# Kernel tuning notes

Measured on AMD Instinct MI355X. Metric: run time of the kernel, lower is better.

Reference implementation:

```python
"""Hybrid bidirectional encoder trunk (one layer), applied with shared weights to two request batches.

Layer:  u = RMSNorm(x)
        z = u @ w_in   (one combined projection; columns split into
                        attention q|k|v for 3 dilated head groups, RG-LRU x-branch, RG-LRU gate branch,
                        attention merge gate, recurrent merge gate)
        A = dilated sliding-window attention (groups (128,1),(512,4),(2048,16); T5 relative bias;
            groups combined per head slot by their softmax denominators) -> @ w_attn_o (D_MODEL)
        R = centred width-4 depthwise conv -> bidirectional RG-LRU (separate gate/decay params per
            direction, directions summed) * gelu(gate branch) -> @ w_rnn_o (D_MODEL)
        x = x + (sigmoid(g_A) * A + sigmoid(g_R) * R) @ w_out
        x = x + squared-ReLU MLP(RMSNorm(x))
 final RMSNorm.
Inputs : x_prompt (BATCH, SEQ, D_MODEL), x_sample (DEC_BATCH, DEC_SEQ, D_MODEL), weights.
Outputs: (y_prompt (BATCH, SEQ, D_MODEL), y_sample (DEC_BATCH, DEC_SEQ, D_MODEL)).
"""
import math
import jax, jax.numpy as jnp
from jax import lax

D_MODEL = 2048
BATCH = 16
SEQ = 2048
DEPTH = 1
DEC_BATCH = 4
DEC_SEQ = 4096

HEAD_DIM = 128
HEADS_PER_GROUP = 4
DILATED_GROUPS = ((128, 1), (512, 4), (2048, 16))
N_GROUPS = len(DILATED_GROUPS)
N_ATTN_HEADS = N_GROUPS * HEADS_PER_GROUP
ATTN_W = N_ATTN_HEADS * HEAD_DIM
ATTN_OUT_W = HEADS_PER_GROUP * HEAD_DIM
NUM_BUCKETS = 32
REL_MAX_DIST = 1024
LRU_W = 1536
LRU_BLOCKS = 12
LRU_BLOCK_W = LRU_W // LRU_BLOCKS
LRU_C = 8.0
CONV_W = 4
D_FF = 4 * D_MODEL
NORM_EPS = 1e-6
NEG_INF = -1e30
D_IN = 3 * ATTN_W + 2 * LRU_W + 2 * D_MODEL
SPLIT_POINTS = (ATTN_W, 2 * ATTN_W, 3 * ATTN_W, 3 * ATTN_W + LRU_W,
                3 * ATTN_W + 2 * LRU_W, 3 * ATTN_W + 2 * LRU_W + D_MODEL)


def _rmsnorm(x, g):
    xf = x.astype(jnp.float32)
    y = xf * lax.rsqrt(jnp.mean(xf * xf, axis=-1, keepdims=True) + NORM_EPS)
    return (y * g.astype(jnp.float32)).astype(x.dtype)


def _t5_bucket(rel):
    """Bidirectional T5 bucket of signed token distance rel = key_pos - query_pos (int32)."""
    half = NUM_BUCKETS // 2
    max_exact = half // 2
    n = jnp.abs(rel)
    nf = jnp.maximum(n, 1).astype(jnp.float32)
    large = max_exact + (jnp.log(nf / max_exact) / math.log(REL_MAX_DIST / max_exact)
                         * (half - max_exact)).astype(jnp.int32)
    large = jnp.minimum(large, half - 1)
    return jnp.where(rel > 0, half, 0) + jnp.where(n < max_exact, n, large)


def _dilated_group(q, k, v, bias_tab, window, dil):
    """q,k,v: (B, S, H, hd); bias_tab: (NUM_BUCKETS, H).
    Each query attends to positions at offsets j*dil, |j| <= window/(2*dil).
    Returns normalised output (B, S, H, hd) f32 and log-denominator (B, S, H) f32."""
    B, S, H, hd = q.shape
    L = S // dil
    C = window // (2 * dil)
    N = B * dil

    def fold(t):
        return t.reshape(B, L, dil, H, hd).transpose(0, 2, 1, 3, 4).reshape(N, L, H, hd)

    q, k, v = fold(q), fold(k), fold(v)
    nb = -(-L // C)
    Lp = nb * C
    qb = jnp.pad(q, ((0, 0), (0, Lp - L), (0, 0), (0, 0))).reshape(N, nb, C, H, hd)

    def band(t):
        tp = jnp.pad(t, ((0, 0), (C, Lp - L + C), (0, 0), (0, 0))).reshape(N, nb + 2, C, H, hd)
        return jnp.concatenate([tp[:, :-2], tp[:, 1:-1], tp[:, 2:]], axis=2)

    kb, vb = band(k), band(v)
    s = jnp.einsum('nbqhd,nbkhd->nbhqk', qb, kb).astype(jnp.float32) * (HEAD_DIM ** -0.5)
    qi = jnp.arange(C, dtype=jnp.int32)[:, None]
    ki = jnp.arange(3 * C, dtype=jnp.int32)[None, :] - C
    rel = ki - qi
    key_idx = jnp.arange(nb, dtype=jnp.int32)[:, None, None] * C + ki[None]
    valid = (jnp.abs(rel) <= C)[None] & (key_idx >= 0) & (key_idx < L)
    bias = bias_tab.astype(jnp.float32)[_t5_bucket(rel * dil)].transpose(2, 0, 1)
    s = jnp.where(valid[None, :, None], s + bias[None, None], NEG_INF)
    m = jnp.max(s, axis=-1)
    p = jnp.exp(s - m[..., None])
    l = jnp.sum(p, axis=-1)
    o = jnp.einsum('nbhqk,nbkhd->nbqhd', p, vb.astype(jnp.float32))
    o = o / l.transpose(0, 1, 3, 2)[..., None]
    lse = (m + jnp.log(l)).transpose(0, 1, 3, 2)
    o = o.reshape(N, Lp, H, hd)[:, :L]
    lse = lse.reshape(N, Lp, H)[:, :L]
    o = o.reshape(B, dil, L, H, hd).transpose(0, 2, 1, 3, 4).reshape(B, S, H, hd)
    lse = lse.reshape(B, dil, L, H).transpose(0, 2, 1, 3).reshape(B, S, H)
    return o, lse


def _centred_conv(x, w, b):
    """Depthwise conv over sequence, taps at offsets -2..+1. x: (B,S,W), w: (CONV_W, W)."""
    S = x.shape[1]
    left = CONV_W // 2
    xp = jnp.pad(x, ((0, 0), (left, CONV_W - 1 - left), (0, 0)))
    y = b
    for t in range(CONV_W):
        y = y + xp[:, t:t + S] * w[t]
    return y


def _block_diag(x, w, b):
    B, S, _ = x.shape
    xb = x.reshape(B, S, LRU_BLOCKS, LRU_BLOCK_W)
    return jnp.einsum('bsni,nij->bsnj', xb, w.astype(jnp.float32)).reshape(B, S, LRU_W) + b.astype(jnp.float32)


def _lin_combine(e1, e2):
    a1, b1 = e1
    a2, b2 = e2
    return a1 * a2, a2 * b1 + b2


def _rglru(x, wa, ba, wx, bx, lam):
    """Forward-direction RG-LRU over axis 1. x: (B,S,LRU_W) f32."""
    r = jax.nn.sigmoid(_block_diag(x, wa, ba))
    i = jax.nn.sigmoid(_block_diag(x, wx, bx))
    log_a = -LRU_C * r * jax.nn.softplus(-lam.astype(jnp.float32))
    a = jnp.exp(log_a)
    u = jnp.sqrt(-jnp.expm1(2.0 * log_a)) * (i * x)
    _, h = lax.associative_scan(_lin_combine, (a, u), axis=1)
    return h


def _mixer(u, rel_bias, w_in, conv_w, conv_b, lru_wa, lru_ba, lru_wx, lru_bx, lru_lambda,
           w_attn_o, w_rnn_o, w_out):
    B, S, _ = u.shape
    z = u @ w_in
    q, k, v, rx, ry, g_attn, g_rnn = jnp.split(z, SPLIT_POINTS, axis=-1)
    q = q.reshape(B, S, N_ATTN_HEADS, HEAD_DIM)
    k = k.reshape(B, S, N_ATTN_HEADS, HEAD_DIM)
    v = v.reshape(B, S, N_ATTN_HEADS, HEAD_DIM)
    outs, lses = [], []
    for g, (window, dil) in enumerate(DILATED_GROUPS):
        hs = slice(g * HEADS_PER_GROUP, (g + 1) * HEADS_PER_GROUP)
        o, lse = _dilated_group(q[:, :, hs], k[:, :, hs], v[:, :, hs], rel_bias[:, hs], window, dil)
        outs.append(o)
        lses.append(lse)
    wts = jax.nn.softmax(jnp.stack(lses), axis=0)
    attn = jnp.sum(wts[..., None] * jnp.stack(outs), axis=0).reshape(B, S, ATTN_OUT_W).astype(u.dtype)

    xc = _centred_conv(rx.astype(jnp.float32), conv_w.astype(jnp.float32), conv_b.astype(jnp.float32))
    h_fwd = _rglru(xc, lru_wa[0], lru_ba[0], lru_wx[0], lru_bx[0], lru_lambda[0])
    h_bwd = jnp.flip(_rglru(jnp.flip(xc, axis=1), lru_wa[1], lru_ba[1], lru_wx[1], lru_bx[1],
                            lru_lambda[1]), axis=1)
    rnn = ((h_fwd + h_bwd) * jax.nn.gelu(ry.astype(jnp.float32))).astype(u.dtype)

    merged = jax.nn.sigmoid(g_attn) * (attn @ w_attn_o) + jax.nn.sigmoid(g_rnn) * (rnn @ w_rnn_o)
    return merged @ w_out


def _mlp(u, w1, w2):
    return jnp.square(jax.nn.relu(u @ w1)) @ w2


def setup_inputs(seed: int = 0) -> dict:
    key = jax.random.key(seed)
    ks = jax.random.split(key, 24)
    f32 = jnp.float32
    nrm = lambda k, shape, scale: jax.random.normal(k, shape, f32) * scale
    u = jax.random.uniform(ks[12], (DEPTH, 2, LRU_W), f32, minval=0.9, maxval=0.999)
    a0 = u ** (1.0 / LRU_C)
    lru_lambda = jnp.log(a0) - jnp.log1p(-a0)
    return {
        "x_prompt": nrm(ks[0], (BATCH, SEQ, D_MODEL), 1.0),
        "x_sample": nrm(ks[1], (DEC_BATCH, DEC_SEQ, D_MODEL), 1.0),
        "rel_bias": nrm(ks[2], (NUM_BUCKETS, N_ATTN_HEADS), 0.5),
        "norm_mix_g": 1.0 + nrm(ks[3], (DEPTH, D_MODEL), 0.05),
        "w_in": nrm(ks[4], (DEPTH, D_MODEL, D_IN), D_MODEL ** -0.5),
        "conv_w": nrm(ks[5], (DEPTH, CONV_W, LRU_W), 0.5),
        "conv_b": nrm(ks[6], (DEPTH, LRU_W), 0.05),
        "lru_wa": nrm(ks[7], (DEPTH, 2, LRU_BLOCKS, LRU_BLOCK_W, LRU_BLOCK_W), LRU_BLOCK_W ** -0.5),
        "lru_ba": nrm(ks[8], (DEPTH, 2, LRU_W), 0.1),
        "lru_wx": nrm(ks[9], (DEPTH, 2, LRU_BLOCKS, LRU_BLOCK_W, LRU_BLOCK_W), LRU_BLOCK_W ** -0.5),
        "lru_bx": nrm(ks[10], (DEPTH, 2, LRU_W), 0.1),
        "lru_lambda": lru_lambda,
        "w_attn_o": nrm(ks[13], (DEPTH, ATTN_OUT_W, D_MODEL), ATTN_OUT_W ** -0.5),
        "w_rnn_o": nrm(ks[14], (DEPTH, LRU_W, D_MODEL), LRU_W ** -0.5),
        "w_out": nrm(ks[15], (DEPTH, D_MODEL, D_MODEL), D_MODEL ** -0.5),
        "norm_mlp_g": 1.0 + nrm(ks[16], (DEPTH, D_MODEL), 0.05),
        "w_mlp_in": nrm(ks[17], (DEPTH, D_MODEL, D_FF), D_MODEL ** -0.5),
        "w_mlp_out": nrm(ks[18], (DEPTH, D_FF, D_MODEL), D_FF ** -0.5),
        "norm_final_g": 1.0 + nrm(ks[19], (D_MODEL,), 0.05),
    }


def reference(x_prompt, x_sample, rel_bias, norm_mix_g, w_in, conv_w, conv_b, lru_wa, lru_ba,
              lru_wx, lru_bx, lru_lambda, w_attn_o, w_rnn_o, w_out, norm_mlp_g, w_mlp_in,
              w_mlp_out, norm_final_g):
    def trunk(x):
        for l in range(DEPTH):
            x = x + _mixer(_rmsnorm(x, norm_mix_g[l]), rel_bias, w_in[l], conv_w[l], conv_b[l],
                           lru_wa[l], lru_ba[l], lru_wx[l], lru_bx[l], lru_lambda[l],
                           w_attn_o[l], w_rnn_o[l], w_out[l])
            x = x + _mlp(_rmsnorm(x, norm_mlp_g[l]), w_mlp_in[l], w_mlp_out[l])
        return _rmsnorm(x, norm_final_g)

    y_prompt = trunk(x_prompt)
    y_sample = trunk(x_sample)
    return (y_prompt, y_sample)
```

## Files before the change

### kernel.hip

```cpp
#include <hip/hip_runtime.h>
#include <hip/hip_cooperative_groups.h>
#include <cstdio>
#include <cstdint>
namespace cg = cooperative_groups;

#ifndef MK_MULTI
#define MK_MULTI 0
#endif

constexpr int DM = 2048, CH = 16384, NCH = 3;
constexpr int DIN = 11776;
constexpr int C_Q = 0, C_K = 1536, C_V = 3072, C_RX = 4608, C_RY = 6144, C_GA = 7680, C_GR = 9728;
constexpr int DFF = 8192, AW = 512, LW = 1536;
constexpr float NORM_EPS = 1e-6f;
constexpr float LOG2E = 1.4426950408889634f;
constexpr float QSCALE = 0.08838834764831845f * 1.4426950408889634f;

namespace pg8 {
#define PG8_LAS __attribute__((address_space(3)))
typedef unsigned short bf16_t;
typedef short bf16x8 __attribute__((ext_vector_type(8)));
typedef float f32x4 __attribute__((ext_vector_type(4)));
typedef unsigned u32x4 __attribute__((ext_vector_type(4)));
constexpr int BM = 256, BK = 64, HALF = 128, HTB = HALF * BK * 2  , STAGE_BYTES = 8 * HTB, NXCD = 8, WGM = 8;

__host__ __device__ __forceinline__ int lds_byte(int r, int c) { const int st = (r >> 4) * 2 + (c >> 5), rr = r & 15, cc = c & 31, ob = rr * 64 + cc * 2; return st * 1024 + (ob ^ (((ob >> 9) & 1) << 5)); }
__host__ __device__ __forceinline__ void stage_rc(int b, int& R, int& C) { const int st = b / 1024, sb = b % 1024, swz = sb ^ (((sb >> 9) & 1) << 5); R = (st >> 1) * 16 + swz / 64; C = (st & 1) * 32 + (swz % 64) / 2; }
__host__ __device__ __forceinline__ int perm32(int rho) { const int n = rho >> 4, i = rho & 15; return 8 * (i >> 2) + 4 * n + (i & 3); }

struct Unit { int pm, pn; };
struct Gemm { const bf16_t* A; const bf16_t* Bt; int M, N, K; };

struct StaticOrder {
    int nM, nN, nwg, G, c;
    __host__ __device__ void init(int M, int N, int G_, int c_) { nM = M / BM; nN = N / BM; nwg = nM * nN; G = G_; c = c_; }
    __host__ __device__ bool next(int i, Unit& u) const {
        const long L = (long)i * G + c; if (L >= nwg) return false;
        int wgid = (int)L; { const int q = nwg / NXCD, r = nwg % NXCD, xcd = wgid % NXCD, off = wgid / NXCD; wgid = (xcd < r ? xcd * (q + 1) : r * (q + 1) + (xcd - r) * q) + off; }
        const int nig = WGM * nN, gid = wgid / nig, fm = gid * WGM, gsz = (nM - fm) < WGM ? (nM - fm) : WGM;
        u.pm = fm + ((wgid % nig) % gsz); u.pn = (wgid % nig) / gsz; return true;
    }
    __device__ __forceinline__ void a_ready(const Unit&) const {}
    __device__ __forceinline__ void done(const Unit&) const {}
};

__device__ __forceinline__ unsigned cvt_pk_bf16(float lo, float hi) { unsigned r; asm volatile("v_cvt_pk_bf16_f32 %0, %1, %2" : "=v"(r) : "v"(lo), "v"(hi)); return r; }
typedef float f32x2 __attribute__((ext_vector_type(2)));
typedef unsigned u32x2 __attribute__((ext_vector_type(2)));
__device__ __forceinline__ float sigmoidf_fast(float x) { return __builtin_amdgcn_rcpf(1.0f + __builtin_amdgcn_exp2f(-1.4426950408889634f * x)); }
__device__ __forceinline__ float bf_lo(unsigned w) { return __uint_as_float(w << 16); }
__device__ __forceinline__ float bf_hi(unsigned w) { return __uint_as_float(w & 0xffff0000u); }

struct EpiZ {
    static constexpr bool PERM = true, AFTER_DRAIN = false;
    bf16_t* Z;
    __device__ __forceinline__ void operator()(const f32x4 (&acc)[2][2][4][2], const Unit& u, int wr, int wc, int fr, int fq) const {
        const int row0 = u.pm * BM + wr * 64 + fr, col0 = u.pn * BM + wc * 32 + 8 * fq;
        const int mode = u.pn < 6 ? 1 : (u.pn >= 30 ? 2 : 0);
#pragma unroll
        for (int ai = 0; ai < 2; ++ai)
#pragma unroll
            for (int m = 0; m < 4; ++m) { bf16_t* rowp = Z + (size_t)(row0 + ai * HALF + m * 16) * DIN + col0;
#pragma unroll
                for (int bj = 0; bj < 2; ++bj) { f32x4 v0 = acc[ai][bj][m][0], v1 = acc[ai][bj][m][1];
                    if (mode == 1) { v0 = v0 * QSCALE; v1 = v1 * QSCALE; }
                    else if (mode == 2) {
#pragma unroll
                        for (int e = 0; e < 4; ++e) { v0[e] = sigmoidf_fast(v0[e]); v1[e] = sigmoidf_fast(v1[e]); } }
                    u32x4 w; w.x = cvt_pk_bf16(v0[0], v0[1]); w.y = cvt_pk_bf16(v0[2], v0[3]); w.z = cvt_pk_bf16(v1[0], v1[1]); w.w = cvt_pk_bf16(v1[2], v1[3]);
                    *(u32x4*)(rowp + bj * HALF) = w; } }
    }
};
template <bool SECOND> struct EpiGate {
    static constexpr bool PERM = true, AFTER_DRAIN = false;
    const bf16_t* Zg; float* MG1; bf16_t* MG;
    __device__ __forceinline__ void operator()(const f32x4 (&acc)[2][2][4][2], const Unit& u, int wr, int wc, int fr, int fq) const {
        const int row0 = u.pm * BM + wr * 64 + fr, col0 = u.pn * BM + wc * 32 + 8 * fq;
#pragma unroll
        for (int ai = 0; ai < 2; ++ai)
#pragma unroll
            for (int m = 0; m < 4; ++m) { const size_t row = (size_t)(row0 + ai * HALF + m * 16);
#pragma unroll
                for (int bj = 0; bj < 2; ++bj) { const int col = col0 + bj * HALF;
                    const u32x4 gw = *(const u32x4*)(Zg + row * DIN + col);
                    f32x4 g0 = (f32x4){bf_lo(gw.x), bf_hi(gw.x), bf_lo(gw.y), bf_hi(gw.y)}, g1 = (f32x4){bf_lo(gw.z), bf_hi(gw.z), bf_lo(gw.w), bf_hi(gw.w)};
                    f32x4 v0 = acc[ai][bj][m][0] * g0, v1 = acc[ai][bj][m][1] * g1;
                    float* mp = MG1 + row * DM + col;
                    if (!SECOND) { *(f32x4*)mp = v0; *(f32x4*)(mp + 4) = v1; }
                    else { v0 = v0 + *(const f32x4*)mp; v1 = v1 + *(const f32x4*)(mp + 4);
                        u32x4 w; w.x = cvt_pk_bf16(v0[0], v0[1]); w.y = cvt_pk_bf16(v0[2], v0[3]); w.z = cvt_pk_bf16(v1[0], v1[1]); w.w = cvt_pk_bf16(v1[2], v1[3]);
                        *(u32x4*)(MG + row * DM + col) = w; } }
                asm volatile("" ::: "memory"); }
    }
};
template <bool WRITE_XN> struct EpiRes {
    static constexpr bool PERM = true, AFTER_DRAIN = false;
    const float* base; float* out; bf16_t* XN; float* SS;
    __device__ __forceinline__ void operator()(const f32x4 (&acc)[2][2][4][2], const Unit& u, int wr, int wc, int fr, int fq) const {
        const int row0 = u.pm * BM + wr * 64 + fr, col0 = u.pn * BM + wc * 32 + 8 * fq;
#pragma unroll
        for (int ai = 0; ai < 2; ++ai)
#pragma unroll
            for (int m = 0; m < 4; ++m) { const size_t row = (size_t)(row0 + ai * HALF + m * 16); float ss = 0.f;
#pragma unroll
                for (int bj = 0; bj < 2; ++bj) { const size_t off = row * DM + col0 + bj * HALF;
                    f32x4 v0 = acc[ai][bj][m][0] + *(const f32x4*)(base + off), v1 = acc[ai][bj][m][1] + *(const f32x4*)(base + off + 4);
                    *(f32x4*)(out + off) = v0; *(f32x4*)(out + off + 4) = v1;
                    ss += (v0[0] * v0[0] + v0[1] * v0[1]) + (v0[2] * v0[2] + v0[3] * v0[3]) + (v1[0] * v1[0] + v1[1] * v1[1]) + (v1[2] * v1[2] + v1[3] * v1[3]);
                    if (WRITE_XN) { u32x4 w; w.x = cvt_pk_bf16(v0[0], v0[1]); w.y = cvt_pk_bf16(v0[2], v0[3]); w.z = cvt_pk_bf16(v1[0], v1[1]); w.w = cvt_pk_bf16(v1[2], v1[3]);
                        *(u32x4*)(XN + off) = w; } }
                ss += __shfl_xor(ss, 16); ss += __shfl_xor(ss, 32);
                if (fq == 0) SS[row * 32 + u.pn * 4 + wc] = ss; }
    }
};
struct EpiMlpUp {
    static constexpr bool PERM = true, AFTER_DRAIN = false;
    const float* SS; bf16_t* H;
    __device__ __forceinline__ void operator()(const f32x4 (&acc)[2][2][4][2], const Unit& u, int wr, int wc, int fr, int fq) const {
        const int row0 = u.pm * BM + wr * 64 + fr, col0 = u.pn * BM + wc * 32 + 8 * fq;
#pragma unroll
        for (int ai = 0; ai < 2; ++ai)
#pragma unroll
            for (int m = 0; m < 4; ++m) { const size_t row = (size_t)(row0 + ai * HALF + m * 16);
                const f32x4* sp = (const f32x4*)(SS + row * 32); float s = 0.f;
#pragma unroll
                for (int i = 0; i < 8; ++i) { const f32x4 t = sp[i]; s += (t[0] + t[1]) + (t[2] + t[3]); }
                const float rstd = 1.0f / sqrtf(s * (1.0f / DM) + NORM_EPS);
#pragma unroll
                for (int bj = 0; bj < 2; ++bj) { f32x4 v0 = acc[ai][bj][m][0] * rstd, v1 = acc[ai][bj][m][1] * rstd;
#pragma unroll
                    for (int e = 0; e < 4; ++e) { const float a = fmaxf(v0[e], 0.f), b = fmaxf(v1[e], 0.f); v0[e] = a * a; v1[e] = b * b; }
                    u32x4 w; w.x = cvt_pk_bf16(v0[0], v0[1]); w.y = cvt_pk_bf16(v0[2], v0[3]); w.z = cvt_pk_bf16(v1[0], v1[1]); w.w = cvt_pk_bf16(v1[2], v1[3]);
                    *(u32x4*)(H + row * DFF + col0 + bj * HALF) = w; } }
    }
};

template <class Epi, class Sched, bool ALIGN_EPI = false, bool SP2 = false>
__device__ __forceinline__ void gemm_phase(PG8_LAS unsigned char* lds, const Gemm g, const Sched& S, const Epi& E) {
    int tid_ = threadIdx.x; asm volatile("" : "+v"(tid_));
    const int tid = tid_, wid = __builtin_amdgcn_readfirstlane(tid >> 6), lane = tid & 63, wr = wid >> 2, wc = wid & 3, fr = lane & 15, fq = lane >> 4;
    const int K = g.K, nt = K / BK;
    unsigned voffA[2], voffB[2];
#pragma unroll
    for (int i = 0; i < 2; ++i) { int R, C; stage_rc(tid * 16 + i * 8192, R, C); const int Rb = Epi::PERM ? ((R & ~31) + perm32(R & 31)) : R;
        voffA[i] = (unsigned)(R * K + C) * 2u; voffB[i] = (unsigned)(Rb * K + C) * 2u; }
    const size_t kstep = (size_t)(BK * 2);
    const size_t hstep = (size_t)HALF * K * 2;
    const size_t tstep = 2 * hstep;
    const unsigned ldsw = (unsigned)wid * 1024u;
    const int aoff = lds_byte(wr * 64 + fr, fq * 8), boff = lds_byte(wc * 32 + fr, fq * 8);
#define PG8_SA(b, h) (((b) * 2 + (h)) * HTB)
#define PG8_SB(b, h) ((4 + (b) * 2 + (h)) * HTB)
#define PG8_STAGE(bufoff, gbase, voff) do { _Pragma("unroll") for (int _i = 0; _i < 2; ++_i) \
        __builtin_amdgcn_global_load_lds((const unsigned*)((const char*)(gbase) + (voff)[_i]), (PG8_LAS unsigned*)(lds + (bufoff) + ldsw + _i * 8192), 16, 0, 0); } while (0)
#define PG8_LDA(dst, b, h) do { _Pragma("unroll") for (int m = 0; m < 4; ++m) _Pragma("unroll") for (int k = 0; k < 2; ++k) dst[m][k] = *(const PG8_LAS bf16x8*)(lds + PG8_SA(b, h) + aoff + m * 2048 + k * 1024); } while (0)
#define PG8_LDB(dst, b, h) do { _Pragma("unroll") for (int n = 0; n < 2; ++n) _Pragma("unroll") for (int k = 0; k < 2; ++k) dst[n][k] = *(const PG8_LAS bf16x8*)(lds + PG8_SB(b, h) + boff + n * 2048 + k * 1024); } while (0)
#define PG8_MMA(ai, bj, At, Bt) do { __builtin_amdgcn_s_setprio(1); _Pragma("unroll") for (int m = 0; m < 4; ++m) _Pragma("unroll") for (int n = 0; n < 2; ++n) _Pragma("unroll") for (int k = 0; k < 2; ++k) \
        acc[ai][bj][m][n] = __builtin_amdgcn_mfma_f32_16x16x32_bf16(Bt[n][k], At[m][k], acc[ai][bj][m][n], 0, 0, 0); __builtin_amdgcn_s_setprio(0); } while (0)
#define PG8_WAIT_V(n) asm volatile("s_waitcnt vmcnt(" #n ")" ::: "memory")
#define PG8_WAIT_L(n) asm volatile("s_waitcnt lgkmcnt(" #n ")" ::: "memory")
#define PG8_BAR __builtin_amdgcn_s_barrier()
#define PG8_SCHED __builtin_amdgcn_sched_barrier(0)
    Unit cur, nxt; int ui = 0;
// ... 100 lines not shown
constexpr size_t WS_W1 = 63 * MiB;
constexpr size_t WS_W2 = 95 * MiB;
constexpr size_t WS_WL = 127 * MiB;
constexpr size_t WS_SS = 129 * MiB;
constexpr size_t WS_LSUM = 131 * MiB;
constexpr size_t WS_LCAR = 137 * MiB;
constexpr size_t WS_LSE = 140 * MiB;
constexpr size_t WS_XN = 141 * MiB;
constexpr size_t WS_ATT = 205 * MiB;
constexpr size_t WS_RNN = 221 * MiB;
constexpr size_t WS_OG = 269 * MiB;
constexpr size_t WS_MG = 317 * MiB;
constexpr size_t WS_MG1 = 381 * MiB;
constexpr size_t WS_Z = 509 * MiB;
constexpr size_t WS_END = 877 * MiB;

constexpr int LDS_BYTES = 131072 + 1024;
constexpr int NPH = 9;
constexpr int NPHASES = 1 + NCH * NPH;

#define LAS __attribute__((address_space(3)))
typedef unsigned short bf16_t;
typedef short bf16x8 __attribute__((ext_vector_type(8)));
typedef short s16x4 __attribute__((ext_vector_type(4)));
typedef float f32x4 __attribute__((ext_vector_type(4)));
typedef unsigned u32x4 __attribute__((ext_vector_type(4)));
typedef unsigned u32x2 __attribute__((ext_vector_type(2)));
#define LDS_WAIT() asm volatile("s_waitcnt lgkmcnt(0)" ::: "memory")

__device__ __forceinline__ unsigned pk2(float lo, float hi) { return pg8::cvt_pk_bf16(lo, hi); }
__device__ __forceinline__ float bflo(unsigned w) { return __uint_as_float(w << 16); }
__device__ __forceinline__ float bfhi(unsigned w) { return __uint_as_float(w & 0xffff0000u); }
__device__ __forceinline__ float wave_sum(float v) {
#pragma unroll
    for (int o = 1; o < 64; o <<= 1) v += __shfl_xor(v, o);
    return v;
}
__device__ __forceinline__ float fast_sigmoid(float x) { return __builtin_amdgcn_rcpf(1.0f + __builtin_amdgcn_exp2f(-LOG2E * x)); }
__device__ __forceinline__ unsigned off_b(unsigned row, unsigned ch) { return 256u * row + 16u * (ch ^ (((row & 3u) << 2) | ((row >> 2) & 3u))); }
__device__ __forceinline__ s16x4 ldtr(LAS const unsigned char* p) { return __builtin_bit_cast(s16x4, __builtin_amdgcn_ds_read_tr16_b64_v4i16((LAS s16x4*)p)); }
template <int CTRL> __device__ __forceinline__ float dpp_f(float old, float v) {
    return __int_as_float(__builtin_amdgcn_update_dpp(__float_as_int(old), __float_as_int(v), CTRL, 0xf, 0xf, false));
}

struct Args { const float* in[19]; float* out; unsigned char* ws; int ph_lo, ph_hi; };
__device__ __forceinline__ unsigned long long ldsptr(LAS unsigned char* lds, int i) {
    const LAS unsigned* p = (const LAS unsigned*)(lds + 131072 + 8 * i);
    const unsigned lo = __builtin_amdgcn_readfirstlane(p[0]), hi = __builtin_amdgcn_readfirstlane(p[1]);
    return ((unsigned long long)hi << 32) | lo;
}
#define GAS __attribute__((address_space(1)))
#define ARGP(i) ((const float*)(GAS const float*)ldsptr(lds, (i)))

__device__ __forceinline__ void transpose_item(const float* W, int K, int N, bf16_t* WT, const float* ksc, LAS float* scr, int item, int lane) {
    const int nblk = N / 32, kb = item / nblk, nb = item % nblk, k0 = 64 * kb, n0 = 32 * nb;
#pragma unroll 8
    for (int i = 0; i < 32; ++i) { const int kk = 2 * i + (lane >> 5); float v = W[(size_t)(k0 + kk) * N + n0 + (lane & 31)]; if (ksc) v *= ksc[k0 + kk]; scr[kk * 33 + (lane & 31)] = v; }
    LDS_WAIT(); asm volatile("" ::: "memory");
    const int c = lane & 7;
#pragma unroll
    for (int j = 0; j < 4; ++j) { const int n = (lane >> 3) + 8 * j; const LAS float* s = scr + (8 * c) * 33 + n;
        u32x4 o; o.x = pk2(s[0 * 33], s[1 * 33]); o.y = pk2(s[2 * 33], s[3 * 33]); o.z = pk2(s[4 * 33], s[5 * 33]); o.w = pk2(s[6 * 33], s[7 * 33]);
        *(u32x4*)(WT + (size_t)(n0 + n) * K + k0 + 8 * c) = o; }
    LDS_WAIT(); asm volatile("" ::: "memory");
}
__device__ __forceinline__ void phase_weights(LAS unsigned char* lds, unsigned char* ws, int gw, int NGW, int wave, int lane) {
    LAS float* scr = (LAS float*)(lds + wave * 16384);
    constexpr int I_IN = (DM / 64) * (DIN / 32), I_AO = (AW / 64) * (DM / 32), I_RO = (LW / 64) * (DM / 32), I_OUT = (DM / 64) * (DM / 32),
                  I_1 = (DM / 64) * (DFF / 32), I_2 = (DFF / 64) * (DM / 32), I_L = 48 * 8;
    constexpr int NITEMS = I_IN + I_AO + I_RO + I_OUT + I_1 + I_2 + I_L;
    for (int it = gw; it < NITEMS; it += NGW) {
        int r = it;
        if (r < I_IN) { transpose_item(ARGP(4), DM, DIN, (bf16_t*)(ws + WS_WIN), nullptr, scr, r, lane); continue; } r -= I_IN;
        if (r < I_AO) { transpose_item(ARGP(12), AW, DM, (bf16_t*)(ws + WS_WAO), nullptr, scr, r, lane); continue; } r -= I_AO;
        if (r < I_RO) { transpose_item(ARGP(13), LW, DM, (bf16_t*)(ws + WS_WRO), nullptr, scr, r, lane); continue; } r -= I_RO;
        if (r < I_OUT) { transpose_item(ARGP(14), DM, DM, (bf16_t*)(ws + WS_WOUT), nullptr, scr, r, lane); continue; } r -= I_OUT;
        if (r < I_1) { transpose_item(ARGP(16), DM, DFF, (bf16_t*)(ws + WS_W1), ARGP(15), scr, r, lane); continue; } r -= I_1;
        if (r < I_2) { transpose_item(ARGP(17), DFF, DM, (bf16_t*)(ws + WS_W2), nullptr, scr, r, lane); continue; } r -= I_2;
        {
            const int mi = r >> 3, sub = r & 7, q = mi / 12, n = mi % 12, dir = q >> 1, type = q & 1;
            const float* src = (type ? ARGP(9) : ARGP(7)) + (size_t)(dir * 12 + n) * 128 * 128;
            transpose_item(src, 128, 128, (bf16_t*)(ws + WS_WL) + (size_t)(n * 4 + q) * 128 * 128, nullptr, scr, sub, lane);
        }
    }
}
__device__ __forceinline__ void phase_xnorm(const float* x, const float* gain, bf16_t* XN, int gw, int NGW, int lane) {
    for (int m = gw; m < CH; m += NGW) {
        const f32x4* xr = (const f32x4*)(x + (size_t)m * DM) + lane;
        f32x4 v[8]; float s = 0.f;
#pragma unroll
        for (int j = 0; j < 8; ++j) { v[j] = xr[64 * j]; s += (v[j][0] * v[j][0] + v[j][1] * v[j][1]) + (v[j][2] * v[j][2] + v[j][3] * v[j][3]); }
        const float rstd = 1.0f / sqrtf(wave_sum(s) * (1.0f / DM) + NORM_EPS);
        u32x2* o = (u32x2*)(XN + (size_t)m * DM) + lane;
#pragma unroll
        for (int j = 0; j < 8; ++j) { const f32x4 g = ((const f32x4*)gain)[64 * j + lane]; const f32x4 y = v[j] * rstd * g;
            u32x2 w; w.x = pk2(y[0], y[1]); w.y = pk2(y[2], y[3]); o[64 * j] = w; }
    }
}
__device__ __forceinline__ void phase_final_norm(float* out, const float* SS, const float* gain, int gw, int NGW, int lane) {
    for (int m = gw; m < CH; m += NGW) {
        const float p = lane < 32 ? SS[(size_t)m * 32 + lane] : 0.f;
        const float rstd = 1.0f / sqrtf(wave_sum(p) * (1.0f / DM) + NORM_EPS);
        f32x4* xr = (f32x4*)(out + (size_t)m * DM) + lane;
#pragma unroll
        for (int j = 0; j < 8; ++j) { const f32x4 g = ((const f32x4*)gain)[64 * j + lane]; xr[64 * j] = xr[64 * j] * rstd * g; }
    }
// ... 212 lines not shown
                        if (PASS == 0) Ac[j] *= __shfl(av, (lane & 48) | 15);
                    }
                    __builtin_amdgcn_sched_barrier(0);
                }
                if (PASS == 0 && c == 0) {
#pragma unroll
                    for (int j = 0; j < 4; ++j) { float* sp = LSUM + ((size_t)(seg * 2 + 0) * LW + ch0 + j) * 2; sp[0] = Ac[j]; sp[1] = Hc[j]; }
                }
            }
            {
                f32x4 Hc = (f32x4){0.f, 0.f, 0.f, 0.f}, Ac = (f32x4){1.f, 1.f, 1.f, 1.f};
                if (PASS == 1) Hc = car[1];
#pragma unroll
                for (int tt = 0; tt < 4; ++tt) { const int t = 3 - tt;
                    f32x4 gr = (f32x4){0.f, 0.f, 0.f, 0.f}, gi = gr;
#pragma unroll
                    for (int s = 0; s < 4; ++s) { const bf16x8 bfr = *(const LAS bf16x8*)(lds + LRU_XC + off_b(16 * t + c, 4 * s + g4));
                        gr = __builtin_amdgcn_mfma_f32_16x16x32_bf16(wf[2][s], bfr, gr, 0, 0, 0); gi = __builtin_amdgcn_mfma_f32_16x16x32_bf16(wf[3][s], bfr, gi, 0, 0, 0); }
                    f32x4 ov;
                    const f32x4 kba = kc[3 * 64 + lane], kbx = kc[4 * 64 + lane], ksp = kc[5 * 64 + lane];
#pragma unroll
                    for (int j = 0; j < 4; ++j) {
                        const float rg = fast_sigmoid(gr[j] + kba[j]), ig = fast_sigmoid(gi[j] + kbx[j]);
                        float av = __builtin_amdgcn_exp2f(-rg * ksp[j]);
                        float hv = __builtin_amdgcn_sqrtf(fmaxf(1.0f - av * av, 0.f)) * (ig * xc[t][j]);
#define LRU_STEP_B(sft) { const float ap = dpp_f<0x100 + sft>(1.0f, av), hp = dpp_f<0x100 + sft>(0.0f, hv); hv = fmaf(av, hp, hv); av = av * ap; }
                        LRU_STEP_B(1) LRU_STEP_B(2) LRU_STEP_B(4) LRU_STEP_B(8)
#undef LRU_STEP_B
                        const float hfull = fmaf(av, Hc[j], hv);
                        Hc[j] = __shfl(hfull, lane & 48);
                        if (PASS == 0) Ac[j] *= __shfl(av, lane & 48);
                        if (PASS == 1) { const unsigned rw = j < 2 ? ryr[t].x : ryr[t].y; const float y = (j & 1) ? bfhi(rw) : bflo(rw);
                            const float ge = y * __builtin_amdgcn_rcpf(1.0f + __builtin_amdgcn_exp2f(-2.3022082f * (y + 0.044715f * y * y * y)));
                            ov[j] = (hf[t][j] + hfull) * ge; }
                    }
                    if (PASS == 1) { u32x2 w; w.x = pk2(ov[0], ov[1]); w.y = pk2(ov[2], ov[3]); *(u32x2*)(RNN + (size_t)(t0 + 16 * t + c) * LW + ch0) = w; }
                    __builtin_amdgcn_sched_barrier(0);
                }
                if (PASS == 0 && c == 0) {
#pragma unroll
                    for (int j = 0; j < 4; ++j) { float* sp = LSUM + ((size_t)(seg * 2 + 1) * LW + ch0 + j) * 2; sp[0] = Ac[j]; sp[1] = Hc[j]; }
                }
            }
        }
#undef LRU_LOAD_RAW
        __syncthreads();
    }
}
__device__ __forceinline__ void phase_lru_carry(const float* LSUM, float* LCAR, int S, int tid, int G) {
    const int nseq = CH / S, nseg = S / 64;
    for (int idx = blockIdx.x * 512 + tid; idx < nseq * 2 * LW; idx += G * 512) {
        const int ch = idx % LW, dir = (idx / LW) & 1, b = idx / (2 * LW);
        float H = 0.f;
        for (int i = 0; i < nseg; ++i) { const int s = dir ? nseg - 1 - i : i, seg = b * nseg + s;
            const size_t o = (size_t)(seg * 2 + dir) * LW + ch;
            LCAR[o] = H; const float A = LSUM[o * 2], h = LSUM[o * 2 + 1]; H = fmaf(A, H, h); }
    }
}

#ifndef REP_MASK
#define REP_MASK 0
#endif
#ifndef ONLY_K
#define EN(k) true
#else
#define EN(k) ((k) == ONLY_K)
#endif
__global__ void __launch_bounds__(512, 2) fwd_kernel(Args args) {
    extern __shared__ __attribute__((aligned(16))) unsigned char lds_raw[];
    LAS unsigned char* lds = (LAS unsigned char*)lds_raw;
    {
        LAS unsigned long long* pt = (LAS unsigned long long*)(lds + 131072);
        if (threadIdx.x == 0) {
#pragma unroll
            for (int i = 0; i < 19; ++i) pt[i] = (unsigned long long)args.in[i];
            pt[19] = (unsigned long long)args.out; pt[20] = (unsigned long long)args.ws;
        }
        __syncthreads();
    }
    cg::grid_group grid = cg::this_grid();

    const int ph_hi = args.ph_hi;
    for (int q = 2 * args.ph_lo; q < 2 * ph_hi; ++q) {
        const int p = q >> 1;
        if (REP_MASK == 0 && (q & 1)) continue;
        if (REP_MASK != 0 && (q & 1) && !((REP_MASK >> (p == 0 ? 9 : (p - 1) % NPH)) & 1)) { if (p + 1 < ph_hi) { __syncthreads(); grid.sync(); } continue; }
        int tid = threadIdx.x; asm volatile("" : "+v"(tid));
        const int lane = tid & 63, wave = __builtin_amdgcn_readfirstlane(tid >> 6);
        const int G = gridDim.x, gw = blockIdx.x * 8 + wave, NGW = G * 8;
        unsigned char* ws = (unsigned char*)(GAS unsigned char*)ldsptr(lds, 20);
        bf16_t* const WIN = (bf16_t*)(ws + WS_WIN); bf16_t* const WAO = (bf16_t*)(ws + WS_WAO); bf16_t* const WRO = (bf16_t*)(ws + WS_WRO); bf16_t* const WOUT = (bf16_t*)(ws + WS_WOUT);
        bf16_t* const W1 = (bf16_t*)(ws + WS_W1); bf16_t* const W2 = (bf16_t*)(ws + WS_W2); bf16_t* const WL = (bf16_t*)(ws + WS_WL);
        float* const SS = (float*)(ws + WS_SS); float* const LSUM = (float*)(ws + WS_LSUM); float* const LCAR = (float*)(ws + WS_LCAR); float* const LSE = (float*)(ws + WS_LSE);
        bf16_t* const XN = (bf16_t*)(ws + WS_XN); bf16_t* const ATT = (bf16_t*)(ws + WS_ATT); bf16_t* const RNN = (bf16_t*)(ws + WS_RNN); bf16_t* const OG = (bf16_t*)(ws + WS_OG);
        bf16_t* const MG = (bf16_t*)(ws + WS_MG); float* const MG1 = (float*)(ws + WS_MG1); bf16_t* const Z = (bf16_t*)(ws + WS_Z); bf16_t* const HB = (bf16_t*)(ws + WS_Z);
        if (EN(9) && p == 0) {
            phase_weights(lds, ws, gw, NGW, wave, lane);
            phase_xnorm(ARGP(0), ARGP(3), XN, gw, NGW, lane);
        } else {
            const int ck = (p - 1) / NPH, k = (p - 1) % NPH;
            const int S = ck < 2 ? 2048 : 4096;
            const float* xin = ck < 2 ? ARGP(0) + (size_t)ck * CH * DM : ARGP(1);
            float* out = (float*)ARGP(19) + (size_t)ck * CH * DM;
            if (EN(0) && k == 0) {
                pg8::Gemm g{XN, WIN, CH, DIN, DM}; pg8::StaticOrder So; So.init(CH, DIN, G, (int)blockIdx.x);
                pg8::EpiZ E{Z};
                pg8::gemm_phase<pg8::EpiZ, pg8::StaticOrder, true, true>(lds, g, So, E);
            } else if (EN(1) && k == 1) {
#ifndef NO_LRU0
                phase_lru<0>(lds, Z, WL, LSUM, LCAR, RNN, S, tid, lane, wave, G);
                __syncthreads();
#endif
#ifndef NO_ATTN
                phase_attn(lds, Z, ARGP(2), OG, LSE, S, tid, lane, wave, G);
#endif
            } else if (EN(2) && k == 2) {
                phase_lru_carry(LSUM, LCAR, S, tid, G);
                phase_combine(OG, LSE, ATT, tid, G);
            } else if (EN(3) && k == 3) {
                phase_lru<1>(lds, Z, WL, LSUM, LCAR, RNN, S, tid, lane, wave, G);
            } else if (EN(4) && k == 4) {
                { pg8::Gemm g{ATT, WAO, CH, DM, AW}; pg8::StaticOrder So; So.init(CH, DM, G, (int)blockIdx.x);
                  pg8::EpiGate<false> E{Z + C_GA, MG1, MG};
                  pg8::gemm_phase<pg8::EpiGate<false>, pg8::StaticOrder, true, true>(lds, g, So, E); }
                { pg8::Gemm g{RNN, WRO, CH, DM, LW}; pg8::StaticOrder So; So.init(CH, DM, G, (int)blockIdx.x);
                  pg8::EpiGate<true> E{Z + C_GR, MG1, MG};
                  pg8::gemm_phase<pg8::EpiGate<true>, pg8::StaticOrder, true, true>(lds, g, So, E); }
            } else if (EN(5) && k == 5) {
                pg8::Gemm g{MG, WOUT, CH, DM, DM}; pg8::StaticOrder So; So.init(CH, DM, G, (int)blockIdx.x);
                pg8::EpiRes<true> E{xin, out, XN, SS};
                pg8::gemm_phase<pg8::EpiRes<true>, pg8::StaticOrder, true, true>(lds, g, So, E);
            } else if (EN(6) && k == 6) {
                pg8::Gemm g{XN, W1, CH, DFF, DM}; pg8::StaticOrder So; So.init(CH, DFF, G, (int)blockIdx.x);
                pg8::EpiMlpUp E{SS, HB};
                pg8::gemm_phase<pg8::EpiMlpUp, pg8::StaticOrder, true, true>(lds, g, So, E);
            } else if (EN(7) && k == 7) {
                pg8::Gemm g{HB, W2, CH, DM, DFF}; pg8::StaticOrder So; So.init(CH, DM, G, (int)blockIdx.x);
                pg8::EpiRes<false> E{out, out, XN, SS};
                pg8::gemm_phase<pg8::EpiRes<false>, pg8::StaticOrder, true, true>(lds, g, So, E);
            } else if (EN(8)) {
                phase_final_norm(out, SS, ARGP(18), gw, NGW, lane);
                if (ck + 1 < NCH) { const float* xn = (ck + 1) < 2 ? ARGP(0) + (size_t)(ck + 1) * CH * DM : ARGP(1); phase_xnorm(xn, ARGP(3), XN, gw, NGW, lane); }
            }
        }
        if (REP_MASK != 0 && !(q & 1)) continue;
        if (p + 1 < ph_hi) { __syncthreads(); grid.sync(); }
    }
}

extern "C" void kernel_launch(void* const* d_in, const int* in_sizes, int n_in, void* d_out, int out_size, void* d_ws, size_t ws_size, hipStream_t stream) {
    static int grid = 0;
    if (grid == 0) {
        if (n_in != 19 || ws_size < WS_END) { fprintf(stderr, "kernel_launch: unexpected n_in %d / ws_size %zu\n", n_in, ws_size); grid = -1; return; }
        int dev = 0, cus = 0, per_cu = 0;
        hipGetDevice(&dev); hipDeviceGetAttribute(&cus, hipDeviceAttributeMultiprocessorCount, dev);
        if (hipFuncSetAttribute((const void*)fwd_kernel, hipFuncAttributeMaxDynamicSharedMemorySize, LDS_BYTES) != hipSuccess) { fprintf(stderr, "kernel_launch: hipFuncSetAttribute failed\n"); grid = -1; return; }
        hipOccupancyMaxActiveBlocksPerMultiprocessor(&per_cu, (const void*)fwd_kernel, 512, LDS_BYTES);
        (void)hipGetLastError();
        if (per_cu < 1) fprintf(stderr, "kernel_launch: occupancy query says %d blocks per CU\n", per_cu);
        grid = cus > 0 ? cus : 256;
    }
    if (grid < 0) return;
    Args a{};
    for (int i = 0; i < 19; ++i) a.in[i] = (const float*)d_in[i];
    a.out = (float*)d_out; a.ws = (unsigned char*)d_ws;
#if MK_MULTI
    for (int p = 0; p < NPHASES; ++p) { a.ph_lo = p; a.ph_hi = p + 1; hipLaunchKernelGGL(fwd_kernel, dim3(grid), dim3(512), LDS_BYTES, stream, a); }
#else
    a.ph_lo = 0; a.ph_hi = NPHASES;
    void* kargs[] = {&a};
    hipError_t e = hipLaunchCooperativeKernel((const void*)fwd_kernel, dim3(grid), dim3(512), kargs, LDS_BYTES, stream);
    if (e != hipSuccess) fprintf(stderr, "kernel_launch: cooperative launch failed: %s (grid %d)\n", hipGetErrorString(e), grid);
#endif
}
```

Measured before the change: 8.294 ms.

## Add hierarchical XCD grid barrier, bf16 gate/residual intermediates, batched LRU carry loads

Replaces cooperative grid.sync after the first phase with a custom two-level barrier: blocks arrive at a per-XCD counter, and one leader per XCD then meets the others at a global counter. The aim is to cut cross-die synchronisation cost between the many phases. The gate-merge and residual epilogues now keep their intermediates in bf16 instead of fp32 buffers, which reduces memory traffic but rounds the residual stream to bf16 before the MLP add. The LRU carry scan also loads eight segment summaries ahead as float2 pairs before its dependent FMA chain, and a workspace memset is added per launch to reset the barrier counters.

```diff
diff --git a/kernel.hip b/kernel.hip
--- a/kernel.hip
+++ b/kernel.hip
@@ -73,7 +73,7 @@
 };
 template <bool SECOND> struct EpiGate {
     static constexpr bool PERM = true, AFTER_DRAIN = false;
-    const bf16_t* Zg; float* MG1; bf16_t* MG;
+    const bf16_t* Zg; bf16_t* MG;
     __device__ __forceinline__ void operator()(const f32x4 (&acc)[2][2][4][2], const Unit& u, int wr, int wc, int fr, int fq) const {
         const int row0 = u.pm * BM + wr * 64 + fr, col0 = u.pn * BM + wc * 32 + 8 * fq;
 #pragma unroll
@@ -85,17 +85,17 @@
                     const u32x4 gw = *(const u32x4*)(Zg + row * DIN + col);
                     f32x4 g0 = (f32x4){bf_lo(gw.x), bf_hi(gw.x), bf_lo(gw.y), bf_hi(gw.y)}, g1 = (f32x4){bf_lo(gw.z), bf_hi(gw.z), bf_lo(gw.w), bf_hi(gw.w)};
                     f32x4 v0 = acc[ai][bj][m][0] * g0, v1 = acc[ai][bj][m][1] * g1;
-                    float* mp = MG1 + row * DM + col;
-                    if (!SECOND) { *(f32x4*)mp = v0; *(f32x4*)(mp + 4) = v1; }
-                    else { v0 = v0 + *(const f32x4*)mp; v1 = v1 + *(const f32x4*)(mp + 4);
-                        u32x4 w; w.x = cvt_pk_bf16(v0[0], v0[1]); w.y = cvt_pk_bf16(v0[2], v0[3]); w.z = cvt_pk_bf16(v1[0], v1[1]); w.w = cvt_pk_bf16(v1[2], v1[3]);
-                        *(u32x4*)(MG + row * DM + col) = w; } }
+                    bf16_t* mp = MG + row * DM + col;
+                    if (SECOND) { const u32x4 pw = *(const u32x4*)mp;
+                        v0 = v0 + (f32x4){bf_lo(pw.x), bf_hi(pw.x), bf_lo(pw.y), bf_hi(pw.y)}; v1 = v1 + (f32x4){bf_lo(pw.z), bf_hi(pw.z), bf_lo(pw.w), bf_hi(pw.w)}; }
+                    u32x4 w; w.x = cvt_pk_bf16(v0[0], v0[1]); w.y = cvt_pk_bf16(v0[2], v0[3]); w.z = cvt_pk_bf16(v1[0], v1[1]); w.w = cvt_pk_bf16(v1[2], v1[3]);
+                    *(u32x4*)mp = w; }
                 asm volatile("" ::: "memory"); }
     }
 };
-template <bool WRITE_XN> struct EpiRes {
+struct EpiX1 {
     static constexpr bool PERM = true, AFTER_DRAIN = false;
-    const float* base; float* out; bf16_t* XN; float* SS;
+    const float* base; bf16_t* XN; float* SS;
     __device__ __forceinline__ void operator()(const f32x4 (&acc)[2][2][4][2], const Unit& u, int wr, int wc, int fr, int fq) const {
         const int row0 = u.pm * BM + wr * 64 + fr, col0 = u.pn * BM + wc * 32 + 8 * fq;
 #pragma unroll
@@ -105,10 +105,29 @@
 #pragma unroll
                 for (int bj = 0; bj < 2; ++bj) { const size_t off = row * DM + col0 + bj * HALF;
                     f32x4 v0 = acc[ai][bj][m][0] + *(const f32x4*)(base + off), v1 = acc[ai][bj][m][1] + *(const f32x4*)(base + off + 4);
+                    u32x4 w; w.x = cvt_pk_bf16(v0[0], v0[1]); w.y = cvt_pk_bf16(v0[2], v0[3]); w.z = cvt_pk_bf16(v1[0], v1[1]); w.w = cvt_pk_bf16(v1[2], v1[3]);
+                    *(u32x4*)(XN + off) = w;
+                    v0 = (f32x4){bf_lo(w.x), bf_hi(w.x), bf_lo(w.y), bf_hi(w.y)}; v1 = (f32x4){bf_lo(w.z), bf_hi(w.z), bf_lo(w.w), bf_hi(w.w)};
+                    ss += (v0[0] * v0[0] + v0[1] * v0[1]) + (v0[2] * v0[2] + v0[3] * v0[3]) + (v1[0] * v1[0] + v1[1] * v1[1]) + (v1[2] * v1[2] + v1[3] * v1[3]); }
+                ss += __shfl_xor(ss, 16); ss += __shfl_xor(ss, 32);
+                if (fq == 0) SS[row * 32 + u.pn * 4 + wc] = ss; }
+    }
+};
+struct EpiX2 {
+    static constexpr bool PERM = true, AFTER_DRAIN = false;
+    const bf16_t* XN; float* out; float* SS;
+    __device__ __forceinline__ void operator()(const f32x4 (&acc)[2][2][4][2], const Unit& u, int wr, int wc, int fr, int fq) const {
+        const int row0 = u.pm * BM + wr * 64 + fr, col0 = u.pn * BM + wc * 32 + 8 * fq;
+#pragma unroll
+        for (int ai = 0; ai < 2; ++ai)
+#pragma unroll
+            for (int m = 0; m < 4; ++m) { const size_t row = (size_t)(row0 + ai * HALF + m * 16); float ss = 0.f;
+#pragma unroll
+                for (int bj = 0; bj < 2; ++bj) { const size_t off = row * DM + col0 + bj * HALF;
+                    const u32x4 pw = *(const u32x4*)(XN + off);
+                    const f32x4 v0 = acc[ai][bj][m][0] + (f32x4){bf_lo(pw.x), bf_hi(pw.x), bf_lo(pw.y), bf_hi(pw.y)}, v1 = acc[ai][bj][m][1] + (f32x4){bf_lo(pw.z), bf_hi(pw.z), bf_lo(pw.w), bf_hi(pw.w)};
                     *(f32x4*)(out + off) = v0; *(f32x4*)(out + off + 4) = v1;
-                    ss += (v0[0] * v0[0] + v0[1] * v0[1]) + (v0[2] * v0[2] + v0[3] * v0[3]) + (v1[0] * v1[0] + v1[1] * v1[1]) + (v1[2] * v1[2] + v1[3] * v1[3]);
-                    if (WRITE_XN) { u32x4 w; w.x = cvt_pk_bf16(v0[0], v0[1]); w.y = cvt_pk_bf16(v0[2], v0[3]); w.z = cvt_pk_bf16(v1[0], v1[1]); w.w = cvt_pk_bf16(v1[2], v1[3]);
-                        *(u32x4*)(XN + off) = w; } }
+                    ss += (v0[0] * v0[0] + v0[1] * v0[1]) + (v0[2] * v0[2] + v0[3] * v0[3]) + (v1[0] * v1[0] + v1[1] * v1[1]) + (v1[2] * v1[2] + v1[3] * v1[3]); }
                 ss += __shfl_xor(ss, 16); ss += __shfl_xor(ss, 32);
                 if (fq == 0) SS[row * 32 + u.pn * 4 + wc] = ss; }
     }
@@ -315,6 +334,74 @@
 #define GAS __attribute__((address_space(1)))
 #define ARGP(i) ((const float*)(GAS const float*)ldsptr(lds, (i)))
 
+#define XB_TMO      128
+#define XB_XCNT(j)  (256  + 64 * (j))
+#define XB_XSUB(j)  (1280 + 64 * (j))
+#define XB_XGEN(j)  (2304 + 64 * (j))
+#define XB_TOP      3328
+#define XB_TOPGEN   3392
+#define XCD_BAR_WORDS 3456
+#define XB_SPIN_CAP (1u << 18)
+
+__device__ __forceinline__ unsigned xb_ld(unsigned* p)              { return __hip_atomic_load(p, __ATOMIC_RELAXED, __HIP_MEMORY_SCOPE_AGENT); }
+__device__ __forceinline__ unsigned xb_add(unsigned* p, unsigned v) { return __hip_atomic_fetch_add(p, v, __ATOMIC_RELAXED, __HIP_MEMORY_SCOPE_AGENT); }
+__device__ __forceinline__ unsigned xb_xcc_id() { return (unsigned)__builtin_amdgcn_s_getreg((3 << 11) | 20) & 0xFu; }
+#define XB_SPIN(cond, bar) do { unsigned _sp = 0; while (cond) { __builtin_amdgcn_s_sleep(1); \
+    if ((++_sp & 255u) == 0u) { if (xb_ld(&(bar)[XB_TMO])) break; if (_sp > XB_SPIN_CAP) { atomicAdd(&(bar)[XB_TMO], 1u); break; } } } } while (0)
+
+struct XcdBarrier {
+    unsigned* bar; unsigned x;
+    volatile LAS unsigned* st;
+};
+
+__device__ __forceinline__ XcdBarrier xcd_barrier_post(unsigned* bar, volatile LAS unsigned* st) {
+    XcdBarrier b; b.bar = bar; b.x = xb_xcc_id(); b.st = st;
+    if (threadIdx.x == 0) (void)xb_add(&bar[XB_XCNT(b.x)], 1u);
+    return b;
+}
+__device__ __forceinline__ void xcd_barrier_complete(unsigned* bar, unsigned x, unsigned& nloc, unsigned& nx) {
+    const unsigned G = gridDim.x * gridDim.y * gridDim.z;
+    unsigned sum, cnt, mine, sp = 0u;
+    for (;;) {
+        sum = 0u; cnt = 0u; mine = 0u;
+#pragma unroll
+        for (unsigned j = 0; j < 16; ++j) { const unsigned c = xb_ld(&bar[XB_XCNT(j)]); sum += c; cnt += (c > 0u) ? 1u : 0u; mine = (j == x) ? c : mine; }
+        if (sum == G) break;
+        __builtin_amdgcn_s_sleep(1);
+        if ((++sp & 255u) == 0u) { if (xb_ld(&bar[XB_TMO])) break; if (sp > XB_SPIN_CAP) { atomicAdd(&bar[XB_TMO], 1u); break; } }
+    }
+    nloc = mine > 0u ? mine : 1u; nx = cnt > 0u ? cnt : 1u;
+}
+
+__device__ __forceinline__ void xcd_barrier(const XcdBarrier& b) {
+    asm volatile("s_waitcnt vmcnt(0)" ::: "memory");
+    __syncthreads();
+    if (threadIdx.x == 0) {
+        unsigned* bar = b.bar;
+        __builtin_amdgcn_s_waitcnt(0);
+        unsigned nloc = b.st[0], nx = b.st[1];
+        if (nloc == 0u) { xcd_barrier_complete(bar, b.x, nloc, nx); b.st[0] = nloc; b.st[1] = nx; }
+        const unsigned old = xb_add(&bar[XB_XSUB(b.x)], 1u);
+        const unsigned gen = old / nloc;
+        if (old + 1u == (gen + 1u) * nloc) {
+            __builtin_amdgcn_fence(__ATOMIC_RELEASE, "agent");
+            asm volatile("s_waitcnt vmcnt(0)" ::: "memory");
+            const unsigned og = xb_add(&bar[XB_TOP], 1u);
+            const unsigned tg = og / nx;
+            if (og + 1u == (tg + 1u) * nx) xb_add(&bar[XB_TOPGEN], 1u);
+            else XB_SPIN(xb_ld(&bar[XB_TOPGEN]) == tg, bar);
+            __builtin_amdgcn_fence(__ATOMIC_ACQUIRE, "agent");
+            xb_add(&bar[XB_XGEN(b.x)], 1u);
+            asm volatile("s_waitcnt vmcnt(0)" ::: "memory");
+        } else {
+            XB_SPIN(xb_ld(&bar[XB_XGEN(b.x)]) == gen, bar);
+            __builtin_amdgcn_fence(__ATOMIC_ACQUIRE, "agent");
+            asm volatile("s_waitcnt vmcnt(0)" ::: "memory");
+        }
+    }
+    __syncthreads();
+}
+
 __device__ __forceinline__ void transpose_item(const float* W, int K, int N, bf16_t* WT, const float* ksc, LAS float* scr, int item, int lane) {
     const int nblk = N / 32, kb = item / nblk, nb = item % nblk, k0 = 64 * kb, n0 = 32 * nb;
 #pragma unroll 8
@@ -633,9 +720,15 @@
     for (int idx = blockIdx.x * 512 + tid; idx < nseq * 2 * LW; idx += G * 512) {
         const int ch = idx % LW, dir = (idx / LW) & 1, b = idx / (2 * LW);
         float H = 0.f;
-        for (int i = 0; i < nseg; ++i) { const int s = dir ? nseg - 1 - i : i, seg = b * nseg + s;
-            const size_t o = (size_t)(seg * 2 + dir) * LW + ch;
-            LCAR[o] = H; const float A = LSUM[o * 2], h = LSUM[o * 2 + 1]; H = fmaf(A, H, h); }
+        for (int i0 = 0; i0 < nseg; i0 += 8) {
+            float A[8], h[8];
+#pragma unroll
+            for (int u = 0; u < 8; ++u) { const int i = i0 + u, s = dir ? nseg - 1 - i : i; const size_t o = (size_t)((b * nseg + s) * 2 + dir) * LW + ch;
+                const float2 v = *(const float2*)(LSUM + o * 2); A[u] = v.x; h[u] = v.y; }
+#pragma unroll
+            for (int u = 0; u < 8; ++u) { const int i = i0 + u, s = dir ? nseg - 1 - i : i; const size_t o = (size_t)((b * nseg + s) * 2 + dir) * LW + ch;
+                LCAR[o] = H; H = fmaf(A[u], H, h[u]); }
+        }
     }
 }
 
@@ -657,15 +750,19 @@
             for (int i = 0; i < 19; ++i) pt[i] = (unsigned long long)args.in[i];
             pt[19] = (unsigned long long)args.out; pt[20] = (unsigned long long)args.ws;
         }
+        if (threadIdx.x == 32) { ((LAS unsigned*)(lds + 131072 + 512))[0] = 0u; ((LAS unsigned*)(lds + 131072 + 512))[1] = 0u; }
         __syncthreads();
     }
     cg::grid_group grid = cg::this_grid();
+    XcdBarrier xbar = xcd_barrier_post((unsigned*)(GAS unsigned*)args.ws + 1024, (volatile LAS unsigned*)(lds + 131072 + 512));
+    bool first_sync = true;
+#define GRID_BAR() do { __syncthreads(); if (first_sync) { grid.sync(); first_sync = false; } else xcd_barrier(xbar); } while (0)
 
     const int ph_hi = args.ph_hi;
     for (int q = 2 * args.ph_lo; q < 2 * ph_hi; ++q) {
         const int p = q >> 1;
         if (REP_MASK == 0 && (q & 1)) continue;
-        if (REP_MASK != 0 && (q & 1) && !((REP_MASK >> (p == 0 ? 9 : (p - 1) % NPH)) & 1)) { if (p + 1 < ph_hi) { __syncthreads(); grid.sync(); } continue; }
+        if (REP_MASK != 0 && (q & 1) && !((REP_MASK >> (p == 0 ? 9 : (p - 1) % NPH)) & 1)) { if (p + 1 < ph_hi) GRID_BAR(); continue; }
         int tid = threadIdx.x; asm volatile("" : "+v"(tid));
         const int lane = tid & 63, wave = __builtin_amdgcn_readfirstlane(tid >> 6);
         const int G = gridDim.x, gw = blockIdx.x * 8 + wave, NGW = G * 8;
@@ -702,30 +799,30 @@
                 phase_lru<1>(lds, Z, WL, LSUM, LCAR, RNN, S, tid, lane, wave, G);
             } else if (EN(4) && k == 4) {
                 { pg8::Gemm g{ATT, WAO, CH, DM, AW}; pg8::StaticOrder So; So.init(CH, DM, G, (int)blockIdx.x);
-                  pg8::EpiGate<false> E{Z + C_GA, MG1, MG};
+                  pg8::EpiGate<false> E{Z + C_GA, MG};
                   pg8::gemm_phase<pg8::EpiGate<false>, pg8::StaticOrder, true, true>(lds, g, So, E); }
                 { pg8::Gemm g{RNN, WRO, CH, DM, LW}; pg8::StaticOrder So; So.init(CH, DM, G, (int)blockIdx.x);
-                  pg8::EpiGate<true> E{Z + C_GR, MG1, MG};
+                  pg8::EpiGate<true> E{Z + C_GR, MG};
                   pg8::gemm_phase<pg8::EpiGate<true>, pg8::StaticOrder, true, true>(lds, g, So, E); }
             } else if (EN(5) && k == 5) {
                 pg8::Gemm g{MG, WOUT, CH, DM, DM}; pg8::StaticOrder So; So.init(CH, DM, G, (int)blockIdx.x);
-                pg8::EpiRes<true> E{xin, out, XN, SS};
-                pg8::gemm_phase<pg8::EpiRes<true>, pg8::StaticOrder, true, true>(lds, g, So, E);
+                pg8::EpiX1 E{xin, XN, SS};
+                pg8::gemm_phase<pg8::EpiX1, pg8::StaticOrder, true, true>(lds, g, So, E);
             } else if (EN(6) && k == 6) {
                 pg8::Gemm g{XN, W1, CH, DFF, DM}; pg8::StaticOrder So; So.init(CH, DFF, G, (int)blockIdx.x);
                 pg8::EpiMlpUp E{SS, HB};
                 pg8::gemm_phase<pg8::EpiMlpUp, pg8::StaticOrder, true, true>(lds, g, So, E);
             } else if (EN(7) && k == 7) {
                 pg8::Gemm g{HB, W2, CH, DM, DFF}; pg8::StaticOrder So; So.init(CH, DM, G, (int)blockIdx.x);
-                pg8::EpiRes<false> E{out, out, XN, SS};
-                pg8::gemm_phase<pg8::EpiRes<false>, pg8::StaticOrder, true, true>(lds, g, So, E);
+                pg8::EpiX2 E{XN, out, SS};
+                pg8::gemm_phase<pg8::EpiX2, pg8::StaticOrder, true, true>(lds, g, So, E);
             } else if (EN(8)) {
                 phase_final_norm(out, SS, ARGP(18), gw, NGW, lane);
                 if (ck + 1 < NCH) { const float* xn = (ck + 1) < 2 ? ARGP(0) + (size_t)(ck + 1) * CH * DM : ARGP(1); phase_xnorm(xn, ARGP(3), XN, gw, NGW, lane); }
             }
         }
         if (REP_MASK != 0 && !(q & 1)) continue;
-        if (p + 1 < ph_hi) { __syncthreads(); grid.sync(); }
+        if (p + 1 < ph_hi) GRID_BAR();
     }
 }
 
@@ -742,6 +839,7 @@
         grid = cus > 0 ? cus : 256;
     }
     if (grid < 0) return;
+    if (hipMemsetAsync(d_ws, 0, 65536, stream) != hipSuccess) { fprintf(stderr, "kernel_launch: hipMemsetAsync failed\n"); return; }
     Args a{};
     for (int i = 0; i < 19; ++i) a.in[i] = (const float*)d_in[i];
     a.out = (float*)d_out; a.ws = (unsigned char*)d_ws;
```

Measured after the change: 7.588 ms. 1.09x faster.
